# Performance work log

Measured on AMD Instinct MI355X. Metric: run time of the kernel, lower is better.

The kernel has to match this reference:

```python
import jax, jax.numpy as jnp
from jax import lax

D_MODEL = 1024
BATCH = 32
SEQ = 256
DEPTH = 2
DEC_BATCH = 2
DEC_SEQ = 2048
PAST_LEN = 512

GRID_W = 64
EPS = 1e-6
N_BRANCH = 3
D_RNN = 1024
LRU_HEADS = 8
LRU_BLOCK = D_RNN // LRU_HEADS
LRU_CONV_W = 4
LRU_C = 8.0
N_HEADS = 8
N_KV_HEADS = 2
KV_GROUPS = N_HEADS // N_KV_HEADS
HEAD_DIM = 128
D_ATTN = N_HEADS * HEAD_DIM
D_KV = N_KV_HEADS * HEAD_DIM
WINDOW = 128
BLOCK_Q = 128
ROPE_BASE = 10000.0
NEG_INF = -1e30
D_POOL = 1024
POOL_WINDOWS = (2, 4, 8, 16)
POOL_GROUP = D_POOL // len(POOL_WINDOWS)
D_IN = D_RNN + D_ATTN + 2 * D_KV + D_POOL + N_BRANCH * D_MODEL
D_FF = 2816
FFN_CONV_W = 3


def rmsnorm(x, g):
    xf = x.astype(jnp.float32)
    xf = xf * lax.rsqrt(jnp.mean(xf * xf, axis=-1, keepdims=True) + EPS)
    return xf.astype(x.dtype) * g


def dwconv(x, w, b, pad_left):
    T = x.shape[1]
    width = w.shape[0]
    xp = jnp.pad(x, ((0, 0), (pad_left, width - 1 - pad_left), (0, 0)))
    y = xp[:, 0:T] * w[0]
    for k in range(1, width):
        y = y + xp[:, k:k + T] * w[k]
    return y + b


def linear_scan(a, b, h0):
    b = b.at[:, 0].add(a[:, 0] * h0)

    def combine(left, right):
        a_l, b_l = left
        a_r, b_r = right
        return a_l * a_r, a_r * b_l + b_r

    _, h = lax.associative_scan(combine, (a, b), axis=1)
    return h


def rglru_direction(x, wa, ba, wx, bx, lam, h0):
    B, T, _ = x.shape
    xb = x.reshape(B, T, LRU_HEADS, LRU_BLOCK)
    r = jax.nn.sigmoid(jnp.einsum('bthi,hij->bthj', xb, wa).reshape(B, T, D_RNN) + ba)
    i = jax.nn.sigmoid(jnp.einsum('bthi,hij->bthj', xb, wx).reshape(B, T, D_RNN) + bx)
    log_a = -LRU_C * r * jax.nn.softplus(-lam)
    a = jnp.exp(log_a)
    b = jnp.sqrt(-jnp.expm1(2.0 * log_a)) * (i * x)
    return linear_scan(a, b, h0)


def rglru_bidir(x, p, h0):
    xf = x.astype(jnp.float32)
    h0 = h0.astype(jnp.float32)
    hf = rglru_direction(xf, p['lru_wa'][0], p['lru_ba'][0], p['lru_wx'][0], p['lru_bx'][0],
                         p['lru_lambda'][0], h0[:, 0])
    hb = jnp.flip(rglru_direction(jnp.flip(xf, 1), p['lru_wa'][1], p['lru_ba'][1], p['lru_wx'][1],
                                  p['lru_bx'][1], p['lru_lambda'][1], h0[:, 1]), 1)
    final = jnp.stack([hf[:, -1], hb[:, 0]], axis=1)
    return (hf + hb).astype(x.dtype), final.astype(x.dtype)


def rope_half(x, pos):
    nf = x.shape[-1] // 2
    freqs = ROPE_BASE ** (-jnp.arange(nf, dtype=jnp.float32) / nf)
    ang = pos.astype(jnp.float32)[:, None] * freqs[None, :]
    cos = jnp.cos(ang)[None, :, None, :]
    sin = jnp.sin(ang)[None, :, None, :]
    xf = x.astype(jnp.float32)
    x1, x2 = xf[..., :nf], xf[..., nf:]
    return jnp.concatenate([x1 * cos - x2 * sin, x1 * sin + x2 * cos], axis=-1)


def axial_rope(x):
    T = x.shape[1]
    rows = T // GRID_W
    row, col = jnp.meshgrid(jnp.arange(rows), jnp.arange(GRID_W), indexing='ij')
    half = x.shape[-1] // 2
    out = jnp.concatenate([rope_half(x[..., :half], row.reshape(-1)),
                           rope_half(x[..., half:], col.reshape(-1))], axis=-1)
    return out.astype(x.dtype)


def sink_logits(sink, B):
    return jnp.broadcast_to(sink.astype(jnp.float32).reshape(1, N_KV_HEADS, KV_GROUPS, 1, 1),
                            (B, N_KV_HEADS, KV_GROUPS, BLOCK_Q, 1))


def attn_context(q, k, v, sink):
    B, S = q.shape[:2]
    scale = HEAD_DIM ** -0.5
    sink_b = sink_logits(sink, B)

    def block(j):
        qj = lax.dynamic_slice_in_dim(q, j * BLOCK_Q, BLOCK_Q, axis=1)
        qj = qj.reshape(B, BLOCK_Q, N_KV_HEADS, KV_GROUPS, HEAD_DIM)
        s = jnp.einsum('bqkgd,bckd->bkgqc', qj, k).astype(jnp.float32) * scale
        pr = jax.nn.softmax(jnp.concatenate([s, sink_b], axis=-1), axis=-1)[..., :S]
        o = jnp.einsum('bkgqc,bckd->bqkgd', pr.astype(v.dtype), v)
        return o.reshape(B, BLOCK_Q, D_ATTN)

    out = lax.map(block, jnp.arange(S // BLOCK_Q))
    return jnp.transpose(out, (1, 0, 2, 3)).reshape(B, S, D_ATTN)


def attn_latent(q, k, v, kc, vc, sink):
    B, T = q.shape[:2]
    Lc = kc.shape[1]
    span = BLOCK_Q + 2 * WINDOW
    scale = HEAD_DIM ** -0.5
    kp = jnp.pad(k, ((0, 0), (WINDOW, WINDOW), (0, 0), (0, 0)))
    vp = jnp.pad(v, ((0, 0), (WINDOW, WINDOW), (0, 0), (0, 0)))
    sink_b = sink_logits(sink, B)

    def block(j):
        start = j * BLOCK_Q
        qj = lax.dynamic_slice_in_dim(q, start, BLOCK_Q, axis=1)
        qj = qj.reshape(B, BLOCK_Q, N_KV_HEADS, KV_GROUPS, HEAD_DIM)
        kj = lax.dynamic_slice_in_dim(kp, start, span, axis=1)
        vj = lax.dynamic_slice_in_dim(vp, start, span, axis=1)
        qpos = start + jnp.arange(BLOCK_Q)
        kpos = start - WINDOW + jnp.arange(span)
        valid = ((jnp.abs(qpos[:, None] - kpos[None, :]) <= WINDOW)
                 & (kpos >= 0)[None, :] & (kpos < T)[None, :])
        s_w = jnp.einsum('bqkgd,bwkd->bkgqw', qj, kj).astype(jnp.float32) * scale
        s_w = jnp.where(valid, s_w, NEG_INF)
        s_c = jnp.einsum('bqkgd,bckd->bkgqc', qj, kc).astype(jnp.float32) * scale
        pr = jax.nn.softmax(jnp.concatenate([s_w, s_c, sink_b], axis=-1), axis=-1)
        o = (jnp.einsum('bkgqw,bwkd->bqkgd', pr[..., :span].astype(vj.dtype), vj)
             + jnp.einsum('bkgqc,bckd->bqkgd', pr[..., span:span + Lc].astype(vc.dtype), vc))
        return o.reshape(B, BLOCK_Q, D_ATTN)

    out = lax.map(block, jnp.arange(T // BLOCK_Q))
    return jnp.transpose(out, (1, 0, 2, 3)).reshape(B, T, D_ATTN)


def multiscale_pool(x, w, scale):
    B, T, _ = x.shape
    xf = x.astype(jnp.float32)
    csum = jnp.concatenate([jnp.zeros((B, 1, D_POOL), jnp.float32), jnp.cumsum(xf, axis=1)], axis=1)
    t = jnp.arange(T)
    parts = []
    for gi, win in enumerate(POOL_WINDOWS):
        c0, c1 = gi * POOL_GROUP, (gi + 1) * POOL_GROUP
        lo = jnp.clip(t - win // 2, 0, T)
        hi = jnp.clip(t + win // 2, 0, T)
        cnt = (hi - lo).astype(jnp.float32)[None, :, None]
        mean = (csum[:, hi, c0:c1] - csum[:, lo, c0:c1]) / cnt
        parts.append(mean - xf[..., c0:c1])
    pooled = jnp.stack(parts, axis=2).astype(x.dtype)
    y = jnp.einsum('btgi,gij->btgj', pooled, w).reshape(B, T, D_POOL)
    return y * scale


def trunk_layer(x, mod, p, ctx_k, ctx_v, ctx_h):
    latent = ctx_k is not None
    B, T, _ = x.shape
    shift1, scale1, gate1, shift2, scale2, gate2 = jnp.split(mod, 6, axis=-1)
    h = rmsnorm(x, p['norm1']) * (1.0 + scale1) + shift1
    proj = h @ p['w_in']
    s0 = D_RNN
    s1 = s0 + D_ATTN
    s2 = s1 + D_KV
    s3 = s2 + D_KV
    s4 = s3 + D_POOL
    xa, q, k, v, xc, g = (proj[..., :s0], proj[..., s0:s1], proj[..., s1:s2],
                          proj[..., s2:s3], proj[..., s3:s4], proj[..., s4:])
    xa = dwconv(xa, p['lru_conv'], p['lru_conv_b'], LRU_CONV_W // 2)
    h0 = ctx_h if latent else jnp.zeros((B, 2, D_RNN), x.dtype)
    ya, h_final = rglru_bidir(xa, p, h0)
    q = q.reshape(B, T, N_HEADS, HEAD_DIM)
    k = k.reshape(B, T, N_KV_HEADS, HEAD_DIM)
    v = v.reshape(B, T, N_KV_HEADS, HEAD_DIM)
    if latent:
        yb = attn_latent(axial_rope(q), axial_rope(k), v, ctx_k, ctx_v, p['attn_sink'])
    else:
        yb = attn_context(q, k, v, p['attn_sink'])
    yc = multiscale_pool(xc, p['pool_w'], p['pool_scale'])
    gates = jax.nn.sigmoid(g + p['b_gate']).reshape(B, T, N_BRANCH, D_MODEL)
    merged = (gates[:, :, 0] * (ya @ p['w_branch'][0])
              + gates[:, :, 1] * (yb @ p['w_branch'][1])
              + gates[:, :, 2] * (yc @ p['w_branch'][2]))
    x = x + gate1 * (merged @ p['w_out'])
    h2 = rmsnorm(x, p['norm2']) * (1.0 + scale2) + shift2
    up = h2 @ p['ffn_up']
    gff = dwconv(up[..., :D_FF], p['ffn_conv'], p['ffn_conv_b'], FFN_CONV_W // 2)
    x = x + gate2 * ((jax.nn.gelu(gff) * up[..., D_FF:]) @ p['ffn_down'])
    return x, k, v, h_final


def setup_inputs(seed: int = 0) -> dict:
    key = jax.random.key(seed)
    ks = iter(jax.random.split(key, 32))

    def nrm(shape, s):
        return jax.random.normal(next(ks), shape, jnp.float32) * s

    u = jax.random.uniform(next(ks), (DEPTH, 2, D_RNN), jnp.float32, minval=0.9, maxval=0.999)
    a0 = u ** (1.0 / LRU_C)
    lru_lambda = jnp.log(a0) - jnp.log1p(-a0)
    return {
        'x_prompt': nrm((BATCH, SEQ, D_MODEL), 1.0),
        'x_sample': nrm((DEC_BATCH, DEC_SEQ, D_MODEL), 1.0),
        'cache_k': nrm((DEC_BATCH, DEPTH, PAST_LEN, N_KV_HEADS, HEAD_DIM), 1.0),
        'cache_v': nrm((DEC_BATCH, DEPTH, PAST_LEN, N_KV_HEADS, HEAD_DIM), 1.0),
        'state_lru': nrm((DEC_BATCH, DEPTH, 2, D_RNN), 0.5),
        'c': nrm((DEC_BATCH, D_MODEL), 1.0),
        'c_ctx': nrm((D_MODEL,), 1.0),
        'w_ada': nrm((DEPTH, D_MODEL, 6 * D_MODEL), 0.5 * D_MODEL ** -0.5),
        'b_ada': nrm((DEPTH, 6 * D_MODEL), 0.02),
        'norm1': 1.0 + nrm((DEPTH, D_MODEL), 0.05),
        'norm2': 1.0 + nrm((DEPTH, D_MODEL), 0.05),
        'w_in': nrm((DEPTH, D_MODEL, D_IN), D_MODEL ** -0.5),
        'b_gate': nrm((DEPTH, N_BRANCH * D_MODEL), 0.1),
        'lru_conv': nrm((DEPTH, LRU_CONV_W, D_RNN), LRU_CONV_W ** -0.5),
        'lru_conv_b': nrm((DEPTH, D_RNN), 0.02),
        'lru_wa': nrm((DEPTH, 2, LRU_HEADS, LRU_BLOCK, LRU_BLOCK), LRU_BLOCK ** -0.5),
        'lru_ba': nrm((DEPTH, 2, D_RNN), 0.1),
        'lru_wx': nrm((DEPTH, 2, LRU_HEADS, LRU_BLOCK, LRU_BLOCK), LRU_BLOCK ** -0.5),
        'lru_bx': nrm((DEPTH, 2, D_RNN), 0.1),
        'lru_lambda': lru_lambda,
        'attn_sink': nrm((DEPTH, N_HEADS), 0.5),
        'pool_w': nrm((DEPTH, len(POOL_WINDOWS), POOL_GROUP, POOL_GROUP), POOL_GROUP ** -0.5),
        'pool_scale': 1.0 + nrm((DEPTH, D_POOL), 0.05),
        'w_branch': nrm((DEPTH, N_BRANCH, D_MODEL, D_MODEL), D_MODEL ** -0.5),
        'w_out': nrm((DEPTH, D_MODEL, D_MODEL), D_MODEL ** -0.5),
        'ffn_up': nrm((DEPTH, D_MODEL, 2 * D_FF), D_MODEL ** -0.5),
        'ffn_conv': nrm((DEPTH, FFN_CONV_W, D_FF), FFN_CONV_W ** -0.5),
        'ffn_conv_b': nrm((DEPTH, D_FF), 0.02),
        'ffn_down': nrm((DEPTH, D_FF, D_MODEL), D_FF ** -0.5),
        'final_norm': 1.0 + nrm((D_MODEL,), 0.05),
    }


def reference(x_prompt, x_sample, cache_k, cache_v, state_lru, c, c_ctx, w_ada, b_ada, norm1, norm2,
              w_in, b_gate, lru_conv, lru_conv_b, lru_wa, lru_ba, lru_wx, lru_bx, lru_lambda, attn_sink,
# ... rest of the reference not shown
```

## Files before the change

kernel.hip:

```cpp
#include <hip/hip_runtime.h>
#include <hip/hip_cooperative_groups.h>
#include <cstdio>
namespace cg = cooperative_groups;

#define LAS __attribute__((address_space(3)))
typedef unsigned short bf16_t;
typedef short bf16x8 __attribute__((ext_vector_type(8)));
typedef float f32x4 __attribute__((ext_vector_type(4)));
typedef unsigned u32x4 __attribute__((ext_vector_type(4)));
typedef unsigned u32x2 __attribute__((ext_vector_type(2)));
typedef short bf16x4 __attribute__((ext_vector_type(4)));

constexpr int MROWS = 12288, MCTX = 8192;
constexpr size_t S24 = (size_t)MROWS * 1024 * 2;
constexpr size_t OFF_WIN = 0;
constexpr size_t OFF_WBR = OFF_WIN + (size_t)6656 * 1024 * 2;
constexpr size_t OFF_WOUT = OFF_WBR + (size_t)3 * 1024 * 1024 * 2;
constexpr size_t OFF_WUP = OFF_WOUT + (size_t)1024 * 1024 * 2;
constexpr size_t OFF_WDN = OFF_WUP + (size_t)5632 * 1024 * 2;
constexpr size_t OFF_GW = OFF_WDN + (size_t)1024 * 2816 * 2;
constexpr size_t OFF_PW = OFF_GW + (size_t)2 * 8 * 256 * 128 * 2;
constexpr size_t OFF_MOD = OFF_PW + (size_t)4 * 256 * 256 * 2;
constexpr size_t OFF_CK = OFF_MOD + (size_t)2 * 3 * 6144 * 4;
constexpr size_t OFF_CV = OFF_CK + (size_t)2 * 2 * 512 * 256 * 2;
constexpr size_t OFF_ROPE = OFF_CV + (size_t)2 * 2 * 512 * 256 * 2;
constexpr size_t OFF_SUMM = OFF_ROPE + (size_t)2 * 64 * 32 * 4;
constexpr size_t OFF_BAR = OFF_SUMM + (size_t)2 * 2 * 16 * 1024 * 2 * 4;
constexpr size_t OFF_ACT0 = OFF_BAR + 16384;
constexpr size_t OFF_XAQ = OFF_ACT0;
constexpr size_t OFF_XC = OFF_XAQ + 2 * S24;
constexpr size_t OFF_KB = OFF_XC + S24;
constexpr size_t OFF_VB = OFF_KB + (size_t)MROWS * 256 * 2;
constexpr size_t OFF_GT = OFF_VB + (size_t)MROWS * 256 * 2;
constexpr size_t OFF_YB = OFF_GT + S24;
constexpr size_t OFF_PL = OFF_YB + S24;
constexpr size_t OFF_YA = OFF_PL + S24;
constexpr size_t OFF_H = OFF_YA + S24;
constexpr size_t OFF_END = OFF_H + S24;
constexpr size_t OFF_U = OFF_XAQ;
constexpr size_t OFF_ACT = OFF_PL;
constexpr size_t OUT_K = (size_t)MROWS * 1024;
constexpr size_t OUT_V = OUT_K + (size_t)32 * 2 * 256 * 256;
constexpr size_t OUT_H = OUT_V + (size_t)32 * 2 * 256 * 256;

struct Params {
    const float *x_prompt, *x_sample, *cache_k, *cache_v, *state_lru, *c, *c_ctx, *w_ada, *b_ada, *norm1, *norm2,
        *w_in, *b_gate, *lru_conv, *lru_conv_b, *lru_wa, *lru_ba, *lru_wx, *lru_bx, *lru_lambda, *attn_sink,
        *pool_w, *pool_scale, *w_branch, *w_out, *ffn_up, *ffn_conv, *ffn_conv_b, *ffn_down, *final_norm;
    float* out; unsigned char* ws;
};

typedef float f32x2_ __attribute__((ext_vector_type(2)));
typedef __bf16 bf16x2_ __attribute__((ext_vector_type(2)));
__device__ __forceinline__ unsigned pack2(float a, float b) { const f32x2_ v = {a, b}; const bf16x2_ r = __builtin_convertvector(v, bf16x2_); return __builtin_bit_cast(unsigned, r); }
__device__ __forceinline__ unsigned short f2bf(float f) { return (unsigned short)(pack2(f, f) & 0xffffu); }
__device__ __forceinline__ float bf2f(unsigned short b) { return __uint_as_float(((unsigned)b) << 16); }
__device__ __forceinline__ int otid() { int t = threadIdx.x; asm volatile("" : "+v"(t)); return t; }
__device__ __forceinline__ float sigmoidf_(float x) { return __builtin_amdgcn_rcpf(1.0f + __expf(-x)); }

constexpr int HTB = 128 * 64 * 2;
__device__ __forceinline__ int lds_byte(int r, int c) { const int st = (r >> 4) * 2 + (c >> 5), rr = r & 15, cc = c & 31, ob = rr * 64 + cc * 2; return st * 1024 + (ob ^ (((ob >> 9) & 1) << 5)); }
__device__ __forceinline__ void stage_rc(int b, int& R, int& C) { const int st = b / 1024, sb = b % 1024, swz = sb ^ (((sb >> 9) & 1) << 5); R = (st >> 1) * 16 + swz / 64; C = (st & 1) * 32 + (swz % 64) / 2; }

struct Unit { const char* a; const char* b; int pm, pn, z, row0, m192; };
struct Sched {
    const char* A; const char* B; int lda, ldb, acol, nM, nN, G, c, tm;
    __device__ __forceinline__ bool next(int i, Unit& u) const {
        const long L = (long)i * G + c; const int nwg = nM * nN; if (L >= nwg) return false;
        int wgid = (int)L; { const int q = nwg / 8, r = nwg % 8, xcd = wgid % 8, off = wgid / 8; wgid = (xcd < r ? xcd * (q + 1) : r * (q + 1) + (xcd - r) * q) + off; }
        const int nig = 8 * nN, gid = wgid / nig, fm = gid * 8, gsz = (nM - fm) < 8 ? (nM - fm) : 8;
        u.pm = fm + ((wgid % nig) % gsz); u.pn = (wgid % nig) / gsz;
        u.a = A + ((size_t)u.pm * tm * lda + (size_t)u.pn * acol) * 2; u.b = B + (size_t)u.pn * 256 * ldb * 2; u.z = 0; u.row0 = u.pm * tm; u.m192 = (tm == 192); return true;
    }
};
struct MergeSched {
    const char* ws; int lda, ldb, c;
    __device__ __forceinline__ bool next(int i, Unit& u) const {
        if (c >= 192 || i >= 6) return false;
        const int nN = 4;
        int wgid = c; { const int q = 24, xcd = wgid % 8, off = wgid / 8; wgid = xcd * q + off; }
        const int nig = 8 * nN, gid = wgid / nig, fm = gid * 8;
        u.pm = fm + ((wgid % nig) % 8); u.pn = (wgid % nig) / 8; u.z = i; u.row0 = u.pm * 256; u.m192 = 0;
        const int j = i >> 1;
        const size_t aoff = (size_t)u.row0 * 1024 * 2;
        size_t ao = OFF_H, bo = OFF_WIN + (size_t)3584 * 1024 * 2;
        if (i & 1) { bo = OFF_WBR; ao = OFF_YA; if (j == 1) ao = OFF_YB; if (j == 2) ao = OFF_XC; }
        u.a = ws + ao + aoff; u.b = ws + bo + ((size_t)j * 1024 + (size_t)u.pn * 256) * 1024 * 2;
        return true;
    }
};

template <class Epi, class SchedT, bool M192 = false>
__device__ __forceinline__ void gemm_phase(LAS unsigned char* lds, const SchedT& S, const int K_, const Epi& E) {
// ... 185 lines not shown
        else if (j == 1) { EpiBranch<1> E{gt, tmp, mg}; E(acc, u, wr, wc, fr, fq); }
        else { EpiBranch<2> E{gt, tmp, mg}; E(acc, u, wr, wc, fr, fq); }
    }
};
struct EpiRes {
    float* x; const float* mod; int goff; const float* xa; const float* xb;
    __device__ __forceinline__ const float* src(unsigned o) const { return o < (unsigned)MCTX * 1024u ? xa + o : xb + (o - (unsigned)MCTX * 1024u); }
    __device__ __forceinline__ void operator()(const f32x4 (&acc)[2][2][4][2], const Unit& u, int wr, int wc, int fr, int fq) const {
        const int c0 = u.pn * 256 + wc * 32 + 4 * fq;
        const int sg0 = seq_group(u.row0), sg1 = seq_group(u.row0 + (u.m192 ? 191 : 255));
        if (sg0 == sg1) {
            const float* gsrc = mod + sg0 * 6144 + goff;
            f32x4 gg[4];
#pragma unroll
            for (int g = 0; g < 4; ++g) gg[g] = *(const f32x4*)(gsrc + c0 + (g >> 1) * 128 + (g & 1) * 16);
#pragma unroll
            for (int ai = 0; ai < 2; ++ai) { if (ai == 1 && u.m192 && wr == 1) continue;
#pragma unroll
                for (int mp = 0; mp < 2; ++mp) {
                    const unsigned ro = (unsigned)(u.row0 + wr * 64 + fr + ai * 128 + mp * 32) * 1024u + (unsigned)c0;
                    f32x4 xv[8];
#pragma unroll
                    for (int k = 0; k < 8; ++k) { const int g = k & 3; xv[k] = *(const f32x4*)src(ro + (k >> 2) * 16384 + (g >> 1) * 128 + (g & 1) * 16); }
#pragma unroll
                    for (int k = 0; k < 8; ++k) { const int g = k & 3, m = mp * 2 + (k >> 2); *(f32x4*)(x + (ro + (k >> 2) * 16384 + (g >> 1) * 128 + (g & 1) * 16)) = xv[k] + gg[g] * acc[ai][g >> 1][m][g & 1]; }
                } }
        } else {
#pragma unroll
            for (int ai = 0; ai < 2; ++ai) { if (ai == 1 && u.m192 && wr == 1) continue;
#pragma unroll
                for (int m = 0; m < 4; ++m) {
                    const int row = u.row0 + wr * 64 + fr + ai * 128 + m * 16;
                    const float* gsrc = mod + seq_group(row) * 6144 + goff + c0;
                    const unsigned ro = (unsigned)row * 1024u + (unsigned)c0;
                    f32x4 xv[4], gv[4];
#pragma unroll
                    for (int g = 0; g < 4; ++g) { xv[g] = *(const f32x4*)src(ro + (g >> 1) * 128 + (g & 1) * 16); gv[g] = *(const f32x4*)(gsrc + (g >> 1) * 128 + (g & 1) * 16); }
#pragma unroll
                    for (int g = 0; g < 4; ++g) *(f32x4*)(x + (ro + (g >> 1) * 128 + (g & 1) * 16)) = xv[g] + gv[g] * acc[ai][g >> 1][m][g & 1];
                } }
        }
    }
};
struct EpiBf {
    bf16_t* dst; int ld;
    __device__ __forceinline__ void operator()(const f32x4 (&acc)[2][2][4][2], const Unit& u, int wr, int wc, int fr, int fq) const {
        EPI_LOOP_BEGIN
            const int col = u.pn * 256 + cl;
            uint2 pk; pk.x = pack2(v[0], v[1]); pk.y = pack2(v[2], v[3]);
            *(uint2*)(dst + (size_t)row * ld + col) = pk;
        EPI_LOOP_END
    }
};
struct EpiPool {
    bf16_t* dst; const float* scale;
    __device__ __forceinline__ void operator()(const f32x4 (&acc)[2][2][4][2], const Unit& u, int wr, int wc, int fr, int fq) const {
        const int c0 = u.pn * 256 + wc * 32 + 4 * fq;
        f32x4 sc[4];
#pragma unroll
        for (int g = 0; g < 4; ++g) sc[g] = *(const f32x4*)(scale + c0 + (g >> 1) * 128 + (g & 1) * 16);
#pragma unroll
        for (int ai = 0; ai < 2; ++ai)
#pragma unroll
            for (int m = 0; m < 4; ++m) { const int row = u.pm * 256 + wr * 64 + fr + ai * 128 + m * 16;
#pragma unroll
                for (int g = 0; g < 4; ++g) { const f32x4 v = acc[ai][g >> 1][m][g & 1] * sc[g];
                    uint2 pk; pk.x = pack2(v[0], v[1]); pk.y = pack2(v[2], v[3]);
                    *(uint2*)(dst + (size_t)row * 1024 + c0 + (g >> 1) * 128 + (g & 1) * 16) = pk; } }
    }
};

struct WPtrs { const float *w_in, *w_branch, *lru_wa, *lru_wx, *pool_w, *w_out, *ffn_up, *ffn_down; unsigned char* ws; };
struct TileDesc { const float* src; int lds_; bf16_t* dst; int ldd, k0, n0, perm; };
__device__ __forceinline__ int swap45(int p) { return (p & ~48) | ((p & 16) << 1) | ((p & 32) >> 1); }
__device__ __forceinline__ TileDesc weight_tile(const WPtrs& P, int l, int t) {
    unsigned char* ws = P.ws; TileDesc d; int r = t; d.perm = 0;
    if (r < 1664) { d.src = P.w_in + (size_t)l * 1024 * 6656; d.lds_ = 6656; d.dst = (bf16_t*)(ws + OFF_WIN); d.ldd = 1024; d.k0 = (r / 104) * 64; d.n0 = (r % 104) * 64; d.perm = (d.n0 >= 1024 && d.n0 < 2304) ? 1 : 0; }
    else if ((r -= 1664) < 128) { const int mat = r / 64; r %= 64; const int dh = r / 4; r %= 4;
        d.src = (mat ? P.lru_wx : P.lru_wa) + (size_t)(l * 16 + dh) * 128 * 128; d.lds_ = 128; d.dst = (bf16_t*)(ws + OFF_GW) + (size_t)dh * 256 * 128 + (size_t)mat * 128 * 128; d.ldd = 128; d.k0 = (r / 2) * 64; d.n0 = (r % 2) * 64; }
    else if ((r -= 128) < 64) { const int g = r / 16; r %= 16; d.src = P.pool_w + (size_t)(l * 4 + g) * 256 * 256; d.lds_ = 256; d.dst = (bf16_t*)(ws + OFF_PW) + (size_t)g * 256 * 256; d.ldd = 256; d.k0 = (r / 4) * 64; d.n0 = (r % 4) * 64; }
    else if ((r -= 64) < 768) { const int j = r / 256; r %= 256; d.src = P.w_branch + (size_t)(l * 3 + j) * 1024 * 1024; d.lds_ = 1024; d.dst = (bf16_t*)(ws + OFF_WBR) + (size_t)j * 1024 * 1024; d.ldd = 1024; d.k0 = (r / 16) * 64; d.n0 = (r % 16) * 64; }
    else if ((r -= 768) < 256) { d.src = P.w_out + (size_t)l * 1024 * 1024; d.lds_ = 1024; d.dst = (bf16_t*)(ws + OFF_WOUT); d.ldd = 1024; d.k0 = (r / 16) * 64; d.n0 = (r % 16) * 64; }
    else if ((r -= 256) < 1408) { d.src = P.ffn_up + (size_t)l * 1024 * 5632; d.lds_ = 5632; d.dst = (bf16_t*)(ws + OFF_WUP); d.ldd = 1024; d.k0 = (r / 88) * 64; d.n0 = (r % 88) * 64; }
    else { r -= 1408; d.src = P.ffn_down + (size_t)l * 2816 * 1024; d.lds_ = 1024; d.dst = (bf16_t*)(ws + OFF_WDN); d.ldd = 2816; d.k0 = (r / 16) * 64; d.n0 = (r % 16) * 64; }
    return d;
}
__device__ __noinline__ void convert_weights_(const float* p0, const float* p1, const float* p2, const float* p3, const float* p4, const float* p5, const float* p6, const float* p7, unsigned char* pws,
                                              int l, LAS unsigned char* lds, int t_begin, int t_end, int first, int stride) {
    const WPtrs P{p0, p1, p2, p3, p4, p5, p6, p7, pws};
    LAS bf16_t* sm = (LAS bf16_t*)lds;
    const int tid = otid();
    const int kk0 = tid >> 4, n4 = (tid & 15) * 4, nn = tid >> 3, ck = tid & 7;
    int t = t_begin + first;
    if (t >= t_end) return;
    TileDesc d = weight_tile(P, l, t);
    f32x4 v0 = *(const f32x4*)(d.src + (size_t)(d.k0 + kk0) * d.lds_ + d.n0 + n4), v1 = *(const f32x4*)(d.src + (size_t)(d.k0 + kk0 + 32) * d.lds_ + d.n0 + n4);
    for (;;) {
        __syncthreads();
#pragma unroll
        for (int e = 0; e < 4; ++e) { sm[(n4 + e) * 72 + kk0] = f2bf(v0[e]); sm[(n4 + e) * 72 + kk0 + 32] = f2bf(v1[e]); }
        __syncthreads();
        const TileDesc cur = d; const int tn = t + stride; const bool more = tn < t_end;
        if (more) { d = weight_tile(P, l, tn); v0 = *(const f32x4*)(d.src + (size_t)(d.k0 + kk0) * d.lds_ + d.n0 + n4); v1 = *(const f32x4*)(d.src + (size_t)(d.k0 + kk0 + 32) * d.lds_ + d.n0 + n4); }
        const u32x4 o = *(const LAS u32x4*)(sm + nn * 72 + ck * 8);
        const int nrow = cur.perm ? swap45(cur.n0 + nn) : (cur.n0 + nn);
        *(u32x4*)(cur.dst + (size_t)nrow * cur.ldd + cur.k0 + ck * 8) = o;
        if (!more) break;
        t = tn;
    }
    __syncthreads();
}

__device__ __forceinline__ void convert_weights(const Params& P, int l, LAS unsigned char* lds, int t_begin, int t_end, int first, int stride) {
    convert_weights_(P.w_in, P.w_branch, P.lru_wa, P.lru_wx, P.pool_w, P.w_out, P.ffn_up, P.ffn_down, P.ws, l, lds, t_begin, t_end, first, stride);
}

__device__ void phase0(const Params& P, LAS unsigned char* lds) {
    const int tid = otid(), G = gridDim.x, c = blockIdx.x;
    { bf16_t* ck = (bf16_t*)(P.ws + OFF_CK); bf16_t* cv = (bf16_t*)(P.ws + OFF_CV);
      for (int i = c * 512 + tid; i < 2 * 2 * 512 * 256; i += G * 512) {
          const int e = i & 255, t = (i >> 8) & 511, b = (i >> 17) & 1, l = i >> 18;
          const size_t si = ((size_t)((b * 2 + l) * 512 + t)) * 256 + e;
          ck[i] = f2bf(P.cache_k[si]); cv[i] = f2bf(P.cache_v[si]); } }
    { float* rc = (float*)(P.ws + OFF_ROPE); float* rs = rc + 2048;
      for (int i = c * 512 + tid; i < 2048; i += G * 512) {
          const int pos = i >> 5, k = i & 31; const float fr = powf(10000.0f, -(float)k / 32.0f); const float ang = (float)pos * fr;
          rc[i] = cosf(ang); rs[i] = sinf(ang); } }
    { LAS float* sv = (LAS float*)lds;
      LAS float* red = sv + 3072;
      __syncthreads();
      for (int i = tid; i < 3072; i += 512) { const int s = i >> 10, k = i & 1023; const float x = s == 0 ? P.c_ctx[k] : P.c[(s - 1) * 1024 + k]; sv[i] = x / (1.0f + expf(-x)); }
      __syncthreads();
      float* mod = (float*)(P.ws + OFF_MOD);
      for (int it = c; it < 384; it += G) {
          const int l = it / 192, cg_ = it % 192, cl = tid & 31, kg = tid >> 5, col = cg_ * 32 + cl;
          const float* w = P.w_ada + (size_t)l * 1024 * 6144 + col;
          float a0 = 0.f, a1 = 0.f, a2 = 0.f;
#pragma unroll 16
          for (int k = kg * 64; k < kg * 64 + 64; ++k) { const float wv = w[(size_t)k * 6144]; a0 += sv[k] * wv; a1 += sv[1024 + k] * wv; a2 += sv[2048 + k] * wv; }
          red[(kg * 3 + 0) * 32 + cl] = a0; red[(kg * 3 + 1) * 32 + cl] = a1; red[(kg * 3 + 2) * 32 + cl] = a2;
          __syncthreads();
          if (tid < 96) { const int s = tid >> 5, cc = tid & 31; float sum = 0.f;
#pragma unroll
              for (int g = 0; g < 16; ++g) sum += red[(g * 3 + s) * 32 + cc];
              mod[(size_t)(l * 3 + s) * 6144 + cg_ * 32 + cc] = sum + P.b_ada[l * 6144 + cg_ * 32 + cc]; }
          __syncthreads();
      } }
}

template <bool FINAL>
__device__ __forceinline__ void norm_rows(float* X, const float* xa, const float* xb, const float* __restrict__ gw, const float* __restrict__ mod, int shift_off, int scale_off, bf16_t* __restrict__ H) {
    const int tid = otid(); const int lane = tid & 63, wv = blockIdx.x * 8 + (tid >> 6), nw = gridDim.x * 8;
    constexpr int R = 3;
    for (int row0 = wv; row0 < MROWS; row0 += R * nw) {
        f32x4 v[R][4];
#pragma unroll
        for (int r = 0; r < R; ++r) { const int row = row0 + r * nw;
#pragma unroll
// ... 12 lines not shown
                const f32x4 g = *(const f32x4*)(gw + col);
                if (FINAL) { f32x4 h;
#pragma unroll
                    for (int e = 0; e < 4; ++e) h[e] = v[r][i][e] * rstd * g[e];
                    *(f32x4*)(X + (size_t)row * 1024 + col) = h; }
                else { const f32x4 sc = *(const f32x4*)(md + scale_off + col), sh = *(const f32x4*)(md + shift_off + col);
                    f32x4 h;
#pragma unroll
                    for (int e = 0; e < 4; ++e) h[e] = v[r][i][e] * rstd * g[e] * (1.0f + sc[e]) + sh[e];
                    uint2 pk; pk.x = pack2(h[0], h[1]); pk.y = pack2(h[2], h[3]);
                    *(uint2*)(H + (size_t)row * 1024 + col) = pk; } }
        }
    }
}
__device__ void norm_phase(const float* xa, const float* xb, const float* __restrict__ gw, const float* __restrict__ mod, int shift_off, int scale_off, bf16_t* __restrict__ H) { norm_rows<false>(nullptr, xa, xb, gw, mod, shift_off, scale_off, H); }
__device__ void final_norm_phase(float* X, const float* __restrict__ gw) { norm_rows<true>(X, X, X + (size_t)MCTX * 1024, gw, nullptr, 0, 0, nullptr); }

template <int HALF>
__device__ __forceinline__ void pool_item(const bf16_t* __restrict__ XC, bf16_t* __restrict__ PL, int it) {
    constexpr int G_ = HALF == 1 ? 0 : (HALF == 2 ? 1 : (HALF == 4 ? 2 : 3));
    const int rs = (it >> 5) * 8, ch = G_ * 256 + (it & 31) * 8;
    const int T = rs < MCTX ? 256 : 2048, row0 = rs < MCTX ? (rs & ~255) : MCTX + ((rs - MCTX) & ~2047), tl0 = rs - row0;
    const bf16_t* base = XC + (size_t)row0 * 1024 + ch;
    constexpr int R = 8 + 2 * HALF;
    bf16x8 xr[R];
#pragma unroll
    for (int i = 0; i < R; ++i) { const int t = tl0 - HALF + i; xr[i] = (bf16x8){0, 0, 0, 0, 0, 0, 0, 0}; if (t >= 0 && t < T) xr[i] = *(const bf16x8*)(base + (size_t)t * 1024); }
    float s[8];
#pragma unroll
    for (int e = 0; e < 8; ++e) { s[e] = 0.f;
#pragma unroll
        for (int i = 0; i < 2 * HALF; ++i) s[e] += bf2f((unsigned short)xr[i][e]); }
#pragma unroll
    for (int j = 0; j < 8; ++j) {
        const int t = tl0 + j;
        const float inv = 1.0f / (float)(min(t + HALF, T) - max(t - HALF, 0));
        float r[8];
#pragma unroll
        for (int e = 0; e < 8; ++e) r[e] = s[e] * inv - bf2f((unsigned short)xr[j + HALF][e]);
        u32x4 o; o.x = pack2(r[0], r[1]); o.y = pack2(r[2], r[3]); o.z = pack2(r[4], r[5]); o.w = pack2(r[6], r[7]);
        *(u32x4*)(PL + (size_t)(row0 + t) * 1024 + ch) = o;
#pragma unroll
        for (int e = 0; e < 8; ++e) s[e] += bf2f((unsigned short)xr[j + 2 * HALF][e]) - bf2f((unsigned short)xr[j][e]);
    }
}
__device__ void pool_phase(const bf16_t* __restrict__ XC, bf16_t* __restrict__ PL) {
    const int tid = otid();
    constexpr int PER_G = (MROWS / 8) * 32;
    for (int idx = blockIdx.x * 512 + tid; idx < 4 * PER_G; idx += gridDim.x * 512) {
        const int g = idx / PER_G, it = idx % PER_G;
        if (g == 0) pool_item<1>(XC, PL, it); else if (g == 1) pool_item<2>(XC, PL, it); else if (g == 2) pool_item<4>(XC, PL, it); else pool_item<8>(XC, PL, it);
    }
}
__device__ __forceinline__ float gelu_tanh(float x) { const float y = 0.7978845608028654f * (x + 0.044715f * x * x * x); const float t = 1.0f - 2.0f * __builtin_amdgcn_rcpf(1.0f + __expf(2.0f * y)); return 0.5f * x * (1.0f + t); }
__device__ void act_phase(const bf16_t* __restrict__ U, bf16_t* __restrict__ ACT, const float* __restrict__ cw, const float* __restrict__ cb) {
    const int tid = otid();
    for (int idx = blockIdx.x * 512 + tid; idx < (MROWS / 16) * 352; idx += gridDim.x * 512) {
        const int rs = (idx / 352) * 16, ch = (idx % 352) * 8;
        const int T = rs < MCTX ? 256 : 2048, row0 = rs < MCTX ? (rs & ~255) : MCTX + ((rs - MCTX) & ~2047), tl0 = rs - row0;
        float w0[8], w1[8], w2[8], bb[8];
#pragma unroll
        for (int e = 0; e < 8; ++e) { w0[e] = cw[ch + e]; w1[e] = cw[2816 + ch + e]; w2[e] = cw[5632 + ch + e]; bb[e] = cb[ch + e]; }
        const bf16_t* up = U + (size_t)rs * 5632 + ch;
        const bf16x8 zero = (bf16x8){0, 0, 0, 0, 0, 0, 0, 0};
        bf16x8 um = tl0 > 0 ? *(const bf16x8*)(up - 5632) : zero;
        bf16x8 u0 = *(const bf16x8*)up;
#pragma unroll 4
        for (int i = 0; i < 16; ++i) {
            const bf16x8 un = (tl0 + i < T - 1) ? *(const bf16x8*)(up + (size_t)(i + 1) * 5632) : zero;
            const bf16x8 vv = *(const bf16x8*)(up + (size_t)i * 5632 + 2816);
            float r[8];
#pragma unroll
            for (int e = 0; e < 8; ++e) { const float gff = w0[e] * bf2f((unsigned short)um[e]) + w1[e] * bf2f((unsigned short)u0[e]) + w2[e] * bf2f((unsigned short)un[e]) + bb[e];
                r[e] = gelu_tanh(gff) * bf2f((unsigned short)vv[e]); }
            u32x4 o; o.x = pack2(r[0], r[1]); o.y = pack2(r[2], r[3]); o.z = pack2(r[4], r[5]); o.w = pack2(r[6], r[7]);
            *(u32x4*)(ACT + (size_t)(rs + i) * 2816 + ch) = o;
            um = u0; u0 = un;
        }
    }
}

__device__ __forceinline__ void rope8(bf16x8& x1, bf16x8& x2, const float* __restrict__ cs, const float* __restrict__ sn) {
#pragma unroll
    for (int e = 0; e < 8; ++e) { const float a = bf2f((unsigned short)x1[e]), b = bf2f((unsigned short)x2[e]); const float c = cs[e], s = sn[e];
        x1[e] = (short)f2bf(a * c - b * s); x2[e] = (short)f2bf(a * s + b * c); }
}
constexpr int VT_OFF = 64 * 272;
constexpr int ABUF = 64 * 272 + 64 * 288;
__device__ void attn_unit(const Params& P, int l, int u, LAS unsigned char* lds) {
    int tid_ = threadIdx.x; asm volatile("" : "+v"(tid_));
    const int tid = tid_, w = tid >> 6, lane = tid & 63, fr = lane & 15, fq = lane >> 4;
    const bf16_t* Q = (const bf16_t*)(P.ws + OFF_XAQ) + (size_t)MROWS * 1024;
    const bf16_t* KB = (const bf16_t*)(P.ws + OFF_KB); const bf16_t* VB = (const bf16_t*)(P.ws + OFF_VB);
    const bf16_t* CK = (const bf16_t*)(P.ws + OFF_CK); const bf16_t* CV = (const bf16_t*)(P.ws + OFF_CV);
    bf16_t* YB = (bf16_t*)(P.ws + OFF_YB);
    bool lat; int head, row0, T, qstart, bidx;
    if (u < 256) { lat = true; bidx = u >> 7; const int rem = u & 127; head = rem >> 4; qstart = (rem & 15) * 128; T = 2048; row0 = MCTX + bidx * 2048; }
    else { const int v = u - 256; lat = false; bidx = 0; const int seq = v >> 4, rem = v & 15; head = rem >> 1; qstart = (rem & 1) * 128; T = 256; row0 = seq * 256; }
    const int kvh = head >> 2;
    const int qpos = qstart + w * 16 + fr;
    bf16x8 qf[4];
    { const bf16_t* qp = Q + (size_t)(row0 + qpos) * 1024 + head * 128 + fq * 8;
#pragma unroll
      for (int kk = 0; kk < 4; ++kk) qf[kk] = *(const bf16x8*)(qp + kk * 32); }
    float m_run = P.attn_sink[l * 8 + head] * 1.4426950408889634f; float l_run = (fq == 0) ? 1.0f : 0.0f;
    f32x4 o[8];
#pragma unroll
    for (int dt = 0; dt < 8; ++dt) o[dt] = (f32x4){0.f, 0.f, 0.f, 0.f};
    int wlo = 0, nwt = 4;
    if (lat) { wlo = max(0, qstart - 128); const int whi = min(T, qstart + 256); nwt = (whi - wlo) >> 6; }
    const int ntiles = nwt + (lat ? 8 : 0);
    const float scale = 0.08838834764831845f * 1.4426950408889634f;
    const int lkey = tid >> 3, lp = tid & 7;
    bf16x8 rk[2][2], rv[2][2];
    auto tile_load = [&](int ti, bf16x8 (&k_)[2], bf16x8 (&v_)[2]) {
        const bf16_t* ksrc; const bf16_t* vsrc;
        if (ti < nwt) { const int k0 = wlo + ti * 64; ksrc = KB + (size_t)(row0 + k0) * 256 + kvh * 128; vsrc = VB + (size_t)(row0 + k0) * 256 + kvh * 128; }
        else { const int k0 = (ti - nwt) * 64; const size_t o_ = ((size_t)((l * 2 + bidx) * 512 + k0)) * 256 + kvh * 128; ksrc = CK + o_; vsrc = CV + o_; }
        const bf16_t* kr = ksrc + (size_t)lkey * 256; k_[0] = *(const bf16x8*)(kr + lp * 8); k_[1] = *(const bf16x8*)(kr + (lp + 8) * 8);
        const bf16_t* vr = vsrc + (size_t)lkey * 256; v_[0] = *(const bf16x8*)(vr + lp * 8); v_[1] = *(const bf16x8*)(vr + (lp + 8) * 8); };
    const int krow = (lkey & 32) | ((lkey & 4) << 2) | ((lkey & 24) >> 1) | (lkey & 3);
    auto tile_store = [&](int b, const bf16x8 (&k_)[2], const bf16x8 (&v_)[2]) {
        LAS unsigned char* kb_ = lds + b * ABUF; LAS unsigned char* vb_ = kb_ + VT_OFF;
        *(LAS bf16x8*)(kb_ + krow * 272 + lp * 16) = k_[0]; *(LAS bf16x8*)(kb_ + krow * 272 + (lp + 8) * 16) = k_[1];
        *(LAS bf16x8*)(vb_ + lkey * 288 + lp * 16) = v_[0]; *(LAS bf16x8*)(vb_ + lkey * 288 + (lp + 8) * 16) = v_[1]; };
    tile_load(0, rk[0], rv[0]);
    tile_load(1, rk[1], rv[1]);
    __syncthreads();
    tile_store(0, rk[0], rv[0]);
    tile_load(2, rk[0], rv[0]);
#pragma unroll 2
// ... 235 lines not shown
    extern __shared__ __attribute__((aligned(16))) unsigned char shm[];
    LAS unsigned char* lds = (LAS unsigned char*)shm;
    cg::grid_group grid = cg::this_grid();
    if (threadIdx.x == 0) *(LAS u32x4*)(lds + 147456) = (u32x4){0u, 0u, 0u, 0u};
    __syncthreads();
    const XcdBarrier xb = xcd_barrier_post((unsigned*)(P.ws + OFF_BAR), (volatile LAS unsigned*)(lds + 147456));
    const int G = gridDim.x, c = blockIdx.x;
    unsigned char* ws = P.ws;
    float* X = P.out;
    bf16_t* H = (bf16_t*)(ws + OFF_H);
    const float* MOD = (const float*)(ws + OFF_MOD);

    REPLOOP(12) phase0(P, lds);
    grid.sync();
    for (int l = 0; l < 2; ++l) {
        const float* mod = MOD + (size_t)l * 3 * 6144;
        const bool hide = (G == 256);
        { const int te = hide ? (l == 0 ? 1856 : 0) : 4992; if (te > 0) convert_weights(P, l, lds, 0, te, c, G); }
        const float* xa0 = l == 0 ? P.x_prompt : X; const float* xb0 = l == 0 ? P.x_sample : X + (size_t)MCTX * 1024;
        REPLOOP(1) norm_phase(xa0, xb0, P.norm1 + l * 1024, mod, 0, 1024, H);
        REPLOOP(11) xcd_barrier_(xb.bar, xb.x, xb.st);
        REPLOOP(2) { Sched S{(const char*)H, (const char*)(ws + OFF_WIN), 1024, 1024, 0, 48, 14, G, c, 256};
          EpiIn E{(bf16_t*)(ws + OFF_XAQ), (bf16_t*)(ws + OFF_XC), (bf16_t*)(ws + OFF_KB), (bf16_t*)(ws + OFF_VB), P.out + OUT_K, P.out + OUT_V, (const float*)(ws + OFF_ROPE), l};
          gemm_phase(lds, S, 1024, E); }
        if (hide && l == 0 && c >= 160) convert_weights(P, l, lds, 1856, 2624, c - 160, G - 160);
        REPLOOP(11) xcd_barrier_(xb.bar, xb.x, xb.st);
        REPLOOP(3) pool_phase((const bf16_t*)(ws + OFF_XC), (bf16_t*)(ws + OFF_PL));
        for (int it = c; it < 1280; it += G) {
            if (it < 256) { REPLOOP(4) attn_unit(P, l, it, lds); }
            else if (it < 512) { const int v = it - 256; REPLOOP(5) lru_unit<0, 4>(P, l, v >> 3, 0, v & 7, lds); }
            else if (it < 768) { const int q = it - 512; REPLOOP(5) lru_unit<1, 2>(P, l, 32 + (q >> 7), (q >> 3) & 15, q & 7, lds); }
            else { REPLOOP(7) attn_unit(P, l, it - 768 + 256, lds); }
        }
        REPLOOP(11) xcd_barrier_(xb.bar, xb.x, xb.st);
        { Sched S{(const char*)(ws + OFF_PL), (const char*)(ws + OFF_PW), 1024, 256, 256, 48, 4, G, c, 256};
          EpiPool E{(bf16_t*)(ws + OFF_XC), P.pool_scale + l * 1024};
          gemm_phase(lds, S, 256, E); }
#ifndef NO_LRU
        for (int it = G - 1 - c; it < 256; it += G) lru_unit<0, 2>(P, l, 32 + (it >> 7), (it >> 3) & 15, it & 7, lds);
#endif
        REPLOOP(11) xcd_barrier_(xb.bar, xb.x, xb.st);
        REPLOOP(6) { MergeSched S{(const char*)ws, 1024, 1024, c};
          EpiMerge E{(bf16_t*)(ws + OFF_GT), P.b_gate + l * 3072, (float*)(ws + OFF_XAQ), (bf16_t*)(ws + OFF_PL)};
          gemm_phase(lds, S, 1024, E); }
        if (hide && c >= 192) convert_weights(P, l, lds, 2624, 4992, c - 192, G - 192);
        REPLOOP(11) xcd_barrier_(xb.bar, xb.x, xb.st);
        { Sched S{(const char*)(ws + OFF_PL), (const char*)(ws + OFF_WOUT), 1024, 1024, 0, 64, 4, G, c, 192};
          EpiRes E{X, mod, 2048, xa0, xb0};
          gemm_phase<EpiRes, Sched, true>(lds, S, 1024, E); }
        REPLOOP(11) xcd_barrier_(xb.bar, xb.x, xb.st);
        norm_phase(X, X + (size_t)MCTX * 1024, P.norm2 + l * 1024, mod, 3072, 4096, H);
        REPLOOP(11) xcd_barrier_(xb.bar, xb.x, xb.st);
        REPLOOP(9) { Sched S{(const char*)H, (const char*)(ws + OFF_WUP), 1024, 1024, 0, 48, 22, G, c, 256};
          EpiBf E{(bf16_t*)(ws + OFF_U), 5632};
          gemm_phase(lds, S, 1024, E); }
        if (hide && l == 0 && c >= 32) convert_weights(P, l + 1, lds, 0, 2624, c - 32, G - 32);
        REPLOOP(11) xcd_barrier_(xb.bar, xb.x, xb.st);
        REPLOOP(10) act_phase((const bf16_t*)(ws + OFF_U), (bf16_t*)(ws + OFF_ACT), P.ffn_conv + (size_t)l * 3 * 2816, P.ffn_conv_b + l * 2816);
        REPLOOP(11) xcd_barrier_(xb.bar, xb.x, xb.st);
        { Sched S{(const char*)(ws + OFF_ACT), (const char*)(ws + OFF_WDN), 2816, 2816, 0, 64, 4, G, c, 192};
          EpiRes E{X, mod, 5120, X, X + (size_t)MCTX * 1024};
          gemm_phase<EpiRes, Sched, true>(lds, S, 2816, E); }
        REPLOOP(11) xcd_barrier_(xb.bar, xb.x, xb.st);
    }
    final_norm_phase(X, P.final_norm);
}

extern "C" void kernel_launch(void* const* d_in, const int* in_sizes, int n_in, void* d_out, int out_size, void* d_ws, size_t ws_size, hipStream_t stream) {
    constexpr size_t kDynLds = 147456 + 16;
    static int grid_blocks = 0;
    if (!grid_blocks) {
        int dev = 0, cus = 0, per_cu = 0;
        hipGetDevice(&dev);
        hipDeviceGetAttribute(&cus, hipDeviceAttributeMultiprocessorCount, dev);
        hipFuncSetAttribute((const void*)mega, hipFuncAttributeMaxDynamicSharedMemorySize, (int)kDynLds);
        hipOccupancyMaxActiveBlocksPerMultiprocessor(&per_cu, mega, 512, kDynLds);
        if (per_cu < 1) per_cu = 1;
        if (per_cu > 1) per_cu = 1;
        grid_blocks = cus * per_cu;
    }
    Params p{};
    const float** pp = (const float**)&p;
    for (int i = 0; i < 30; ++i) pp[i] = (const float*)d_in[i];
    p.out = (float*)d_out; p.ws = (unsigned char*)d_ws;
    if (ws_size < OFF_END) { fprintf(stderr, "workspace too small: %zu < %zu\n", ws_size, (size_t)OFF_END); }
    hipMemsetAsync((unsigned char*)d_ws + OFF_BAR, 0, 16384, stream);
    void* args[] = {&p};
    hipError_t e = hipLaunchCooperativeKernel((void*)mega, dim3(grid_blocks), dim3(512), args, kDynLds, stream);
    if (e != hipSuccess) fprintf(stderr, "cooperative launch failed: %s (grid %d)\n", hipGetErrorString(e), grid_blocks);
}
```

Before: 1.861 ms.

## Fuse FFN depthwise conv and GELU gating into the up-projection epilogue

The FFN up-projection weights are stored interleaved so each 256-column GEMM tile holds matching gate and value channels. The epilogue can then apply the width-3 depthwise conv (neighbour rows fetched through DPP lane shifts), the tanh-GELU and the gating multiply, and write the activation directly. Rows at 64-row tile edges, which lack a neighbour inside the tile, are patched in a small fix-up phase from saved boundary rows. This removes the write and re-read of the full up-projection output, in exchange for a heavier epilogue, an extra side buffer and more complex indexing.

New measurement: 1.780 ms. 4.3% less time.

```diff
diff --git a/kernel.hip b/kernel.hip
--- a/kernel.hip
+++ b/kernel.hip
@@ -37,8 +37,10 @@
 constexpr size_t OFF_YA = OFF_PL + S24;
 constexpr size_t OFF_H = OFF_YA + S24;
 constexpr size_t OFF_END = OFF_H + S24;
-constexpr size_t OFF_U = OFF_XAQ;
-constexpr size_t OFF_ACT = OFF_PL;
+constexpr size_t OFF_ACT = OFF_XAQ;
+constexpr size_t OFF_SU = OFF_END;
+constexpr size_t OFF_SV = OFF_SU + (size_t)192 * 4 * 2816 * 2;
+constexpr size_t OFF_END2 = OFF_SV + (size_t)192 * 2 * 2816 * 2;
 constexpr size_t OUT_K = (size_t)MROWS * 1024;
 constexpr size_t OUT_V = OUT_K + (size_t)32 * 2 * 256 * 256;
 constexpr size_t OUT_H = OUT_V + (size_t)32 * 2 * 256 * 256;
@@ -330,6 +332,57 @@
         EPI_LOOP_END
     }
 };
+__device__ __forceinline__ float dpp_f(float old, float src, const int ctrl_sel) {
+    const int o = __float_as_int(old), v = __float_as_int(src);
+    int r;
+    if (ctrl_sel == 0) r = __builtin_amdgcn_update_dpp(o, v, 0x111, 0xf, 0xf, false);
+    else if (ctrl_sel == 1) r = __builtin_amdgcn_update_dpp(o, v, 0x101, 0xf, 0xf, false);
+    else if (ctrl_sel == 2) r = __builtin_amdgcn_update_dpp(o, v, 0x121, 0xf, 0xf, false);
+    else r = __builtin_amdgcn_update_dpp(o, v, 0x12f, 0xf, 0xf, false);
+    return __int_as_float(r);
+}
+__device__ __forceinline__ float gelu_tanh(float x) { const float y = 0.7978845608028654f * (x + 0.044715f * x * x * x); const float t = 1.0f - 2.0f * __builtin_amdgcn_rcpf(1.0f + __expf(2.0f * y)); return 0.5f * x * (1.0f + t); }
+struct EpiUp {
+    bf16_t* act; bf16_t* su; bf16_t* sv; const float* cw; const float* cb;
+    __device__ __forceinline__ void operator()(const f32x4 (&acc)[2][2][4][2], const Unit& u, int wr, int wc, int fr, int fq) const {
+#pragma unroll
+        for (int n = 0; n < 2; ++n) {
+            const int ch = u.pn * 128 + wc * 32 + 16 * n + 4 * fq;
+            const f32x4 w0 = *(const f32x4*)(cw + ch), w1 = *(const f32x4*)(cw + 2816 + ch), w2 = *(const f32x4*)(cw + 5632 + ch), bb = *(const f32x4*)(cb + ch);
+#pragma unroll
+            for (int ai = 0; ai < 2; ++ai) {
+                const int rowg = u.row0 + ai * 128 + wr * 64;
+                f32x4 ub[4];
+#pragma unroll
+                for (int m = 0; m < 4; ++m)
+#pragma unroll
+                    for (int e = 0; e < 4; ++e) ub[m][e] = bf2f(f2bf(acc[ai][0][m][n][e]));
+#pragma unroll
+                for (int m = 0; m < 4; ++m) {
+                    const int row = rowg + m * 16 + fr;
+                    f32x4 r;
+#pragma unroll
+                    for (int e = 0; e < 4; ++e) {
+                        const float pl = m > 0 ? dpp_f(0.f, ub[m > 0 ? m - 1 : 0][e], 2) : 0.f;
+                        const float pv = dpp_f(pl, ub[m][e], 0);
+                        const float nl = m < 3 ? dpp_f(0.f, ub[m < 3 ? m + 1 : 3][e], 3) : 0.f;
+                        const float nv = dpp_f(nl, ub[m][e], 1);
+                        const float gff = w0[e] * pv + w1[e] * ub[m][e] + w2[e] * nv + bb[e];
+                        r[e] = gelu_tanh(gff) * bf2f(f2bf(acc[ai][1][m][n][e]));
+                    }
+                    const bool edge = (m == 0 && fr == 0) || (m == 3 && fr == 15);
+                    if (!edge) { uint2 pk; pk.x = pack2(r[0], r[1]); pk.y = pack2(r[2], r[3]); *(uint2*)(act + (size_t)row * 2816 + ch) = pk; }
+                    if ((m == 0 && fr < 2) || (m == 3 && fr >= 14)) {
+                        const int slot = m == 0 ? fr : fr - 12; const int g64 = rowg >> 6;
+                        uint2 pk; pk.x = pack2(ub[m][0], ub[m][1]); pk.y = pack2(ub[m][2], ub[m][3]);
+                        *(uint2*)(su + ((size_t)g64 * 4 + slot) * 2816 + ch) = pk;
+                        if (edge) { const f32x4 vv = acc[ai][1][m][n]; uint2 pv2; pv2.x = pack2(vv[0], vv[1]); pv2.y = pack2(vv[2], vv[3]); *(uint2*)(sv + ((size_t)g64 * 2 + (m == 0 ? 0 : 1)) * 2816 + ch) = pv2; }
+                    }
+                }
+            }
+        }
+    }
+};
 struct EpiPool {
     bf16_t* dst; const float* scale;
     __device__ __forceinline__ void operator()(const f32x4 (&acc)[2][2][4][2], const Unit& u, int wr, int wc, int fr, int fq) const {
@@ -349,17 +402,18 @@
 };
 
 struct WPtrs { const float *w_in, *w_branch, *lru_wa, *lru_wx, *pool_w, *w_out, *ffn_up, *ffn_down; unsigned char* ws; };
-struct TileDesc { const float* src; int lds_; bf16_t* dst; int ldd, k0, n0, perm; };
+struct TileDesc { const float* src; int lds_; bf16_t* dst; int ldd, k0, n0, perm, nd; };
 __device__ __forceinline__ int swap45(int p) { return (p & ~48) | ((p & 16) << 1) | ((p & 32) >> 1); }
 __device__ __forceinline__ TileDesc weight_tile(const WPtrs& P, int l, int t) {
-    unsigned char* ws = P.ws; TileDesc d; int r = t; d.perm = 0;
+    unsigned char* ws = P.ws; TileDesc d; int r = t; d.perm = 0; d.nd = -1;
     if (r < 1664) { d.src = P.w_in + (size_t)l * 1024 * 6656; d.lds_ = 6656; d.dst = (bf16_t*)(ws + OFF_WIN); d.ldd = 1024; d.k0 = (r / 104) * 64; d.n0 = (r % 104) * 64; d.perm = (d.n0 >= 1024 && d.n0 < 2304) ? 1 : 0; }
     else if ((r -= 1664) < 128) { const int mat = r / 64; r %= 64; const int dh = r / 4; r %= 4;
         d.src = (mat ? P.lru_wx : P.lru_wa) + (size_t)(l * 16 + dh) * 128 * 128; d.lds_ = 128; d.dst = (bf16_t*)(ws + OFF_GW) + (size_t)dh * 256 * 128 + (size_t)mat * 128 * 128; d.ldd = 128; d.k0 = (r / 2) * 64; d.n0 = (r % 2) * 64; }
     else if ((r -= 128) < 64) { const int g = r / 16; r %= 16; d.src = P.pool_w + (size_t)(l * 4 + g) * 256 * 256; d.lds_ = 256; d.dst = (bf16_t*)(ws + OFF_PW) + (size_t)g * 256 * 256; d.ldd = 256; d.k0 = (r / 4) * 64; d.n0 = (r % 4) * 64; }
     else if ((r -= 64) < 768) { const int j = r / 256; r %= 256; d.src = P.w_branch + (size_t)(l * 3 + j) * 1024 * 1024; d.lds_ = 1024; d.dst = (bf16_t*)(ws + OFF_WBR) + (size_t)j * 1024 * 1024; d.ldd = 1024; d.k0 = (r / 16) * 64; d.n0 = (r % 16) * 64; }
     else if ((r -= 768) < 256) { d.src = P.w_out + (size_t)l * 1024 * 1024; d.lds_ = 1024; d.dst = (bf16_t*)(ws + OFF_WOUT); d.ldd = 1024; d.k0 = (r / 16) * 64; d.n0 = (r % 16) * 64; }
-    else if ((r -= 256) < 1408) { d.src = P.ffn_up + (size_t)l * 1024 * 5632; d.lds_ = 5632; d.dst = (bf16_t*)(ws + OFF_WUP); d.ldd = 1024; d.k0 = (r / 88) * 64; d.n0 = (r % 88) * 64; }
+    else if ((r -= 256) < 1408) { d.src = P.ffn_up + (size_t)l * 1024 * 5632; d.lds_ = 5632; d.dst = (bf16_t*)(ws + OFF_WUP); d.ldd = 1024; d.k0 = (r / 88) * 64; d.n0 = (r % 88) * 64;
+        { const int isv = d.n0 >= 2816, c0 = isv ? d.n0 - 2816 : d.n0; d.nd = (c0 >> 7) * 256 + (c0 & 127) + (isv ? 128 : 0); } }
     else { r -= 1408; d.src = P.ffn_down + (size_t)l * 2816 * 1024; d.lds_ = 1024; d.dst = (bf16_t*)(ws + OFF_WDN); d.ldd = 2816; d.k0 = (r / 16) * 64; d.n0 = (r % 16) * 64; }
     return d;
 }
@@ -381,7 +435,7 @@
         const TileDesc cur = d; const int tn = t + stride; const bool more = tn < t_end;
         if (more) { d = weight_tile(P, l, tn); v0 = *(const f32x4*)(d.src + (size_t)(d.k0 + kk0) * d.lds_ + d.n0 + n4); v1 = *(const f32x4*)(d.src + (size_t)(d.k0 + kk0 + 32) * d.lds_ + d.n0 + n4); }
         const u32x4 o = *(const LAS u32x4*)(sm + nn * 72 + ck * 8);
-        const int nrow = cur.perm ? swap45(cur.n0 + nn) : (cur.n0 + nn);
+        const int nrow = cur.perm ? swap45(cur.n0 + nn) : ((cur.nd >= 0 ? cur.nd : cur.n0) + nn);
         *(u32x4*)(cur.dst + (size_t)nrow * cur.ldd + cur.k0 + ck * 8) = o;
         if (!more) break;
         t = tn;
@@ -500,31 +554,26 @@
         if (g == 0) pool_item<1>(XC, PL, it); else if (g == 1) pool_item<2>(XC, PL, it); else if (g == 2) pool_item<4>(XC, PL, it); else pool_item<8>(XC, PL, it);
     }
 }
-__device__ __forceinline__ float gelu_tanh(float x) { const float y = 0.7978845608028654f * (x + 0.044715f * x * x * x); const float t = 1.0f - 2.0f * __builtin_amdgcn_rcpf(1.0f + __expf(2.0f * y)); return 0.5f * x * (1.0f + t); }
-__device__ void act_phase(const bf16_t* __restrict__ U, bf16_t* __restrict__ ACT, const float* __restrict__ cw, const float* __restrict__ cb) {
+__device__ void ffn_fix_phase(const bf16_t* __restrict__ SU, const bf16_t* __restrict__ SV, bf16_t* __restrict__ ACT, const float* __restrict__ cw, const float* __restrict__ cb) {
     const int tid = otid();
-    for (int idx = blockIdx.x * 512 + tid; idx < (MROWS / 16) * 352; idx += gridDim.x * 512) {
-        const int rs = (idx / 352) * 16, ch = (idx % 352) * 8;
-        const int T = rs < MCTX ? 256 : 2048, row0 = rs < MCTX ? (rs & ~255) : MCTX + ((rs - MCTX) & ~2047), tl0 = rs - row0;
-        float w0[8], w1[8], w2[8], bb[8];
-#pragma unroll
-        for (int e = 0; e < 8; ++e) { w0[e] = cw[ch + e]; w1[e] = cw[2816 + ch + e]; w2[e] = cw[5632 + ch + e]; bb[e] = cb[ch + e]; }
-        const bf16_t* up = U + (size_t)rs * 5632 + ch;
+    for (int idx = blockIdx.x * 512 + tid; idx < 384 * 352; idx += gridDim.x * 512) {
+        const int br = idx / 352, ch = (idx % 352) * 8;
+        const int g = br >> 1, last = br & 1;
+        const int row = g * 64 + (last ? 63 : 0);
+        const int T = row < MCTX ? 256 : 2048, row0 = row < MCTX ? (row & ~255) : MCTX + ((row - MCTX) & ~2047), tl = row - row0;
         const bf16x8 zero = (bf16x8){0, 0, 0, 0, 0, 0, 0, 0};
-        bf16x8 um = tl0 > 0 ? *(const bf16x8*)(up - 5632) : zero;
-        bf16x8 u0 = *(const bf16x8*)up;
-#pragma unroll 4
-        for (int i = 0; i < 16; ++i) {
-            const bf16x8 un = (tl0 + i < T - 1) ? *(const bf16x8*)(up + (size_t)(i + 1) * 5632) : zero;
-            const bf16x8 vv = *(const bf16x8*)(up + (size_t)i * 5632 + 2816);
-            float r[8];
-#pragma unroll
-            for (int e = 0; e < 8; ++e) { const float gff = w0[e] * bf2f((unsigned short)um[e]) + w1[e] * bf2f((unsigned short)u0[e]) + w2[e] * bf2f((unsigned short)un[e]) + bb[e];
-                r[e] = gelu_tanh(gff) * bf2f((unsigned short)vv[e]); }
-            u32x4 o; o.x = pack2(r[0], r[1]); o.y = pack2(r[2], r[3]); o.z = pack2(r[4], r[5]); o.w = pack2(r[6], r[7]);
-            *(u32x4*)(ACT + (size_t)(rs + i) * 2816 + ch) = o;
-            um = u0; u0 = un;
-        }
+        bf16x8 um, u0, un;
+        if (last) { um = *(const bf16x8*)(SU + ((size_t)g * 4 + 2) * 2816 + ch); u0 = *(const bf16x8*)(SU + ((size_t)g * 4 + 3) * 2816 + ch);
+                    un = tl < T - 1 ? *(const bf16x8*)(SU + ((size_t)(g + 1) * 4 + 0) * 2816 + ch) : zero; }
+        else { um = tl > 0 ? *(const bf16x8*)(SU + ((size_t)(g - 1) * 4 + 3) * 2816 + ch) : zero; u0 = *(const bf16x8*)(SU + ((size_t)g * 4 + 0) * 2816 + ch);
+               un = *(const bf16x8*)(SU + ((size_t)g * 4 + 1) * 2816 + ch); }
+        const bf16x8 vv = *(const bf16x8*)(SV + ((size_t)g * 2 + last) * 2816 + ch);
+        float r[8];
+#pragma unroll
+        for (int e = 0; e < 8; ++e) { const float gff = cw[ch + e] * bf2f((unsigned short)um[e]) + cw[2816 + ch + e] * bf2f((unsigned short)u0[e]) + cw[5632 + ch + e] * bf2f((unsigned short)un[e]) + cb[ch + e];
+            r[e] = gelu_tanh(gff) * bf2f((unsigned short)vv[e]); }
+        u32x4 o; o.x = pack2(r[0], r[1]); o.y = pack2(r[2], r[3]); o.z = pack2(r[4], r[5]); o.w = pack2(r[6], r[7]);
+        *(u32x4*)(ACT + (size_t)row * 2816 + ch) = o;
     }
 }
 
@@ -866,11 +915,11 @@
         norm_phase(X, X + (size_t)MCTX * 1024, P.norm2 + l * 1024, mod, 3072, 4096, H);
         REPLOOP(11) xcd_barrier_(xb.bar, xb.x, xb.st);
         REPLOOP(9) { Sched S{(const char*)H, (const char*)(ws + OFF_WUP), 1024, 1024, 0, 48, 22, G, c, 256};
-          EpiBf E{(bf16_t*)(ws + OFF_U), 5632};
+          EpiUp E{(bf16_t*)(ws + OFF_ACT), (bf16_t*)(ws + OFF_SU), (bf16_t*)(ws + OFF_SV), P.ffn_conv + (size_t)l * 3 * 2816, P.ffn_conv_b + l * 2816};
           gemm_phase(lds, S, 1024, E); }
         if (hide && l == 0 && c >= 32) convert_weights(P, l + 1, lds, 0, 2624, c - 32, G - 32);
         REPLOOP(11) xcd_barrier_(xb.bar, xb.x, xb.st);
-        REPLOOP(10) act_phase((const bf16_t*)(ws + OFF_U), (bf16_t*)(ws + OFF_ACT), P.ffn_conv + (size_t)l * 3 * 2816, P.ffn_conv_b + l * 2816);
+        REPLOOP(10) ffn_fix_phase((const bf16_t*)(ws + OFF_SU), (const bf16_t*)(ws + OFF_SV), (bf16_t*)(ws + OFF_ACT), P.ffn_conv + (size_t)l * 3 * 2816, P.ffn_conv_b + l * 2816);
         REPLOOP(11) xcd_barrier_(xb.bar, xb.x, xb.st);
         { Sched S{(const char*)(ws + OFF_ACT), (const char*)(ws + OFF_WDN), 2816, 2816, 0, 64, 4, G, c, 192};
           EpiRes E{X, mod, 5120, X, X + (size_t)MCTX * 1024};
@@ -897,7 +946,7 @@
     const float** pp = (const float**)&p;
     for (int i = 0; i < 30; ++i) pp[i] = (const float*)d_in[i];
     p.out = (float*)d_out; p.ws = (unsigned char*)d_ws;
-    if (ws_size < OFF_END) { fprintf(stderr, "workspace too small: %zu < %zu\n", ws_size, (size_t)OFF_END); }
+    if (ws_size < OFF_END2 + 262144) { fprintf(stderr, "workspace too small: %zu < %zu\n", ws_size, (size_t)OFF_END2 + 262144); }
     hipMemsetAsync((unsigned char*)d_ws + OFF_BAR, 0, 16384, stream);
     void* args[] = {&p};
     hipError_t e = hipLaunchCooperativeKernel((void*)mega, dim3(grid_blocks), dim3(512), args, kDynLds, stream);
```
